# Optimization experiments

Measured on AMD Instinct MI355X. Metric: run time of the kernel, lower is better.

Reference implementation:

```python
import jax, jax.numpy as jnp
from jax import lax

D_MODEL = 2048
BATCH = 8
SEQ = 2048
DEPTH = 4
DEC_BATCH = 8
DEC_SEQ = 16
PAST_LEN = 4096

CHUNK = 64
N_BRANCH = 4
MIX_W = 512
RWKV_HEADS = 8
RWKV_HEAD = 64
W_RANK = 96
A_RANK = 96
G_RANK = 256
GN_EPS = 64e-5
RWKV_COLS = 3 * MIX_W + W_RANK + A_RANK + G_RANK
RWKV_SPLITS = (MIX_W, 2 * MIX_W, 3 * MIX_W, 3 * MIX_W + W_RANK, 3 * MIX_W + W_RANK + A_RANK)
GMLP_CHUNK = 128
GMLP_GROUPS = 8
GMLP_GDIM = MIX_W // GMLP_GROUPS
CONV_W = 31
ATTN_HEADS = 8
ATTN_HEAD = 64
BAND_PAST_CHUNKS = 8
BAND_PAST = BAND_PAST_CHUNKS * CHUNK
REL_CLIP = 128
D_FF = ((8 * D_MODEL // 3 + 255) // 256) * 256
OFF_RWKV = 0
OFF_GMLP = OFF_RWKV + RWKV_COLS
OFF_CONV = OFF_GMLP + 2 * MIX_W
OFF_ATTN = OFF_CONV + 2 * MIX_W
OFF_GATE = OFF_ATTN + 3 * MIX_W
IN_COLS = OFF_GATE + N_BRANCH * D_MODEL


def rms_norm(x, g, eps=1e-6):
    xf = x.astype(jnp.float32)
    y = xf * lax.rsqrt(jnp.mean(xf * xf, -1, keepdims=True) + eps)
    return (y * g.astype(jnp.float32)).astype(x.dtype)


def layer_norm(x, g, b, eps=1e-5):
    xf = x.astype(jnp.float32)
    mu = jnp.mean(xf, -1, keepdims=True)
    var = jnp.mean(jnp.square(xf - mu), -1, keepdims=True)
    y = (xf - mu) * lax.rsqrt(var + eps) * g.astype(jnp.float32) + b.astype(jnp.float32)
    return y.astype(x.dtype)


def wkv7_scan(S0, r, w, k, v, a, b):
    def step(S, inp):
        r_t, w_t, k_t, v_t, a_t, b_t = inp
        sa = jnp.einsum("bhvk,bhk->bhv", S, a_t)
        S = S * w_t[:, :, None, :] + sa[..., None] * b_t[:, :, None, :] + v_t[..., None] * k_t[:, :, None, :]
        return S, jnp.einsum("bhvk,bhk->bhv", S, r_t)
    xs = tuple(jnp.swapaxes(t, 0, 1) for t in (r, w, k, v, a, b))
    S, ys = lax.scan(step, S0, xs)
    return jnp.swapaxes(ys, 0, 1), S


def rwkv_mixer(p, shift_prev, S0, lw):
    B, T, _ = p.shape
    f32 = jnp.float32
    prev = jnp.concatenate([shift_prev[:, None, :].astype(p.dtype), p[:, :-1]], axis=1)
    xs = p.astype(f32) + lw["rwkv_mu"].astype(f32) * (prev.astype(f32) - p.astype(f32))
    r, k, v, wl, al, gl = jnp.split(xs, RWKV_SPLITS, axis=-1)
    log_w = -jax.nn.softplus(-(lw["rwkv_w0"].astype(f32) + jnp.tanh(wl) @ lw["rwkv_w2"].astype(f32))) - 0.5
    decay = jnp.exp(-jnp.exp(log_w))
    a = jax.nn.sigmoid(lw["rwkv_a0"].astype(f32) + al @ lw["rwkv_a2"].astype(f32))
    g = jax.nn.sigmoid(gl) @ lw["rwkv_g2"].astype(f32)
    heads = lambda t: t.reshape(B, T, RWKV_HEADS, RWKV_HEAD)
    kk = heads(k * lw["rwkv_kk"].astype(f32))
    kk = kk * lax.rsqrt(jnp.maximum(jnp.sum(kk * kk, -1, keepdims=True), 1e-24))
    k = k * (1.0 + (a - 1.0) * lw["rwkv_ka"].astype(f32))
    r_h, k_h, v_h, a_h = heads(r), heads(k), heads(v), heads(a)
    y, S = wkv7_scan(S0.astype(f32), r_h, heads(decay), k_h, v_h, -kk, kk * a_h)
    mu_y = jnp.mean(y, -1, keepdims=True)
    var_y = jnp.mean(jnp.square(y - mu_y), -1, keepdims=True)
    y = ((y - mu_y) * lax.rsqrt(var_y + GN_EPS)).reshape(B, T, MIX_W)
    y = y * lw["rwkv_gn_w"].astype(f32) + lw["rwkv_gn_b"].astype(f32)
    bonus = (jnp.sum(r_h * k_h * lw["rwkv_rk"].astype(f32), -1, keepdims=True) * v_h).reshape(B, T, MIX_W)
    o = (y + bonus) * g
    return o.astype(p.dtype), p[:, -1], S.astype(S0.dtype)


def gmlp_mixer(p, lw):
    B, T, _ = p.shape
    u = jax.nn.gelu(p[..., :MIX_W])
    v = layer_norm(jax.nn.gelu(p[..., MIX_W:]), lw["gmlp_ln_w"], lw["gmlp_ln_b"])
    L = min(T, GMLP_CHUNK)
    mask = jnp.tril(jnp.ones((L, L), dtype=bool))
    w_s = jnp.where(mask[None], lw["gmlp_ws"][:, :L, :L], 0)
    vc = v.reshape(B, T // L, L, GMLP_GROUPS, GMLP_GDIM)
    mixed = jnp.einsum("gij,bcjgd->bcigd", w_s, vc) + lw["gmlp_bs"][:, :L].T[None, None, :, :, None]
    return u * mixed.reshape(B, T, MIX_W), v


def conv_mixer(p, conv_prev, lw):
    z = p[..., :MIX_W] * jax.nn.sigmoid(p[..., MIX_W:])
    zp = jnp.concatenate([conv_prev.astype(z.dtype), z], axis=1)
    y = lax.conv_general_dilated(zp, lw["conv_dw"][:, None, :].astype(z.dtype), window_strides=(1,),
                                 padding="VALID", dimension_numbers=("NWC", "WIO", "NWC"),
                                 feature_group_count=MIX_W) + lw["conv_dw_b"].astype(z.dtype)
    y = jax.nn.silu(layer_norm(y, lw["conv_ln_w"], lw["conv_ln_b"]))
    return y, zp[:, -(CONV_W - 1):]


def rel_bias(table, q_off, tq, tk):
    rel = (q_off + jnp.arange(tq))[:, None] - jnp.arange(tk)[None, :]
    return table[:, jnp.clip(rel, -REL_CLIP, REL_CLIP) + REL_CLIP].astype(jnp.float32)


def band_attention_prompt(q, k, v, table):
    B, T, H, Dh = q.shape
    NC = T // CHUNK
    NB = BAND_PAST_CHUNKS + 1
    pad = ((0, 0), (BAND_PAST, 0), (0, 0), (0, 0))
    idx = jnp.arange(NC)[:, None] + jnp.arange(NB)[None, :]
    kb = jnp.pad(k, pad).reshape(B, NC + BAND_PAST_CHUNKS, CHUNK, H, Dh)[:, idx].reshape(B, NC, NB * CHUNK, H, Dh)
    vb = jnp.pad(v, pad).reshape(B, NC + BAND_PAST_CHUNKS, CHUNK, H, Dh)[:, idx].reshape(B, NC, NB * CHUNK, H, Dh)
    qc = q.reshape(B, NC, CHUNK, H, Dh)
    s = jnp.einsum("bcqhd,bckhd->bchqk", qc, kb).astype(jnp.float32) * (Dh ** -0.5)
    s = s + rel_bias(table, BAND_PAST, CHUNK, NB * CHUNK)[None, None]
    valid = (jnp.arange(NC)[:, None] * CHUNK + jnp.arange(NB * CHUNK)[None, :]) >= BAND_PAST
    s = jnp.where(valid[None, :, None, None, :], s, -1e30)
    pr = jax.nn.softmax(s, axis=-1).astype(v.dtype)
    return jnp.einsum("bchqk,bckhd->bcqhd", pr, vb).reshape(B, T, H * Dh)


def band_attention_sample(q, k, v, cache_k, cache_v, table):
    B, T, H, Dh = q.shape
    L = cache_k.shape[1]
    kb = jnp.concatenate([cache_k.astype(k.dtype), k], axis=1)
    vb = jnp.concatenate([cache_v.astype(v.dtype), v], axis=1)
    s = jnp.einsum("bqhd,bkhd->bhqk", q, kb).astype(jnp.float32) * (Dh ** -0.5)
    s = s + rel_bias(table, L, T, L + T)[None]
    pr = jax.nn.softmax(s, axis=-1).astype(v.dtype)
    return jnp.einsum("bhqk,bkhd->bqhd", pr, vb).reshape(B, T, H * Dh)


def hybrid_layer(x, lw, rwkv_shift0, rwkv_S0, conv0, kv_cache):
    B, T, _ = x.shape
    h = rms_norm(x, lw["norm_mix"])
    proj = h @ lw["w_in"]
    o_rwkv, shift_new, S_new = rwkv_mixer(proj[..., OFF_RWKV:OFF_GMLP], rwkv_shift0, rwkv_S0, lw)
    o_gmlp, v_gmlp = gmlp_mixer(proj[..., OFF_GMLP:OFF_CONV], lw)
    o_conv, conv_new = conv_mixer(proj[..., OFF_CONV:OFF_ATTN], conv0, lw)
    qkv = proj[..., OFF_ATTN:OFF_GATE].reshape(B, T, 3, ATTN_HEADS, ATTN_HEAD)
    q, k, v = qkv[:, :, 0], qkv[:, :, 1], qkv[:, :, 2]
    if kv_cache is None:
        o_attn = band_attention_prompt(q, k, v, lw["attn_rel_bias"])
        rows = min(BAND_PAST, T)
        k_new, v_new = k[:, T - rows:], v[:, T - rows:]
    else:
        o_attn = band_attention_sample(q, k, v, kv_cache[0], kv_cache[1], lw["attn_rel_bias"])
        k_new, v_new = k, v
    gates = jax.nn.sigmoid(proj[..., OFF_GATE:])
    branches = (o_rwkv, o_gmlp, o_conv, o_attn)
    merged = gates[..., :D_MODEL] * (branches[0] @ lw["w_branch"][0])
    for n in range(1, N_BRANCH):
        merged = merged + gates[..., n * D_MODEL:(n + 1) * D_MODEL] * (branches[n] @ lw["w_branch"][n])
    x = x + merged @ lw["w_out"]
    h2 = rms_norm(x, lw["norm_ffn"])
    gu = h2 @ lw["w_ffn_in"]
    x = x + (jax.nn.silu(gu[..., :D_FF]) * gu[..., D_FF:]) @ lw["w_ffn_out"]
    return x, (shift_new, S_new, conv_new, k_new, v_new, v_gmlp)


def setup_inputs(seed: int = 0) -> dict:
    key = jax.random.key(seed)
    ks = iter(jax.random.split(key, 40))
    nrm = lambda shape, scale: scale * jax.random.normal(next(ks), shape, jnp.float32)
    uni = lambda shape, lo, hi: jax.random.uniform(next(ks), shape, jnp.float32, lo, hi)
    attn_rows = min(BAND_PAST, PAST_LEN)
    return {
        "x_prompt": nrm((BATCH, SEQ, D_MODEL), 1.0),
        "x_sample": nrm((DEC_BATCH, DEC_SEQ, D_MODEL), 1.0),
        "state_rwkv_shift": nrm((DEPTH, DEC_BATCH, RWKV_COLS), 1.0),
        "state_rwkv_wkv": nrm((DEPTH, DEC_BATCH, RWKV_HEADS, RWKV_HEAD, RWKV_HEAD), 0.5),
        "cache_conv": nrm((DEPTH, DEC_BATCH, CONV_W - 1, MIX_W), 0.5),
        "cache_attn_k": nrm((DEPTH, DEC_BATCH, attn_rows, ATTN_HEADS, ATTN_HEAD), 1.0),
        "cache_attn_v": nrm((DEPTH, DEC_BATCH, attn_rows, ATTN_HEADS, ATTN_HEAD), 1.0),
        "norm_mix": 1.0 + nrm((DEPTH, D_MODEL), 0.02),
        "norm_ffn": 1.0 + nrm((DEPTH, D_MODEL), 0.02),
        "norm_final": 1.0 + nrm((D_MODEL,), 0.02),
        "w_in": nrm((DEPTH, D_MODEL, IN_COLS), D_MODEL ** -0.5),
        "rwkv_mu": uni((DEPTH, RWKV_COLS), 0.0, 1.0),
        "rwkv_w0": uni((DEPTH, MIX_W), -2.5, 1.5),
        "rwkv_w2": nrm((DEPTH, W_RANK, MIX_W), 0.5 * W_RANK ** -0.5),
        "rwkv_a0": nrm((DEPTH, MIX_W), 0.1),
        "rwkv_a2": nrm((DEPTH, A_RANK, MIX_W), 0.5 * A_RANK ** -0.5),
        "rwkv_g2": nrm((DEPTH, G_RANK, MIX_W), G_RANK ** -0.5),
        "rwkv_kk": 0.85 + nrm((DEPTH, MIX_W), 0.02),
        "rwkv_ka": 1.0 + nrm((DEPTH, MIX_W), 0.02),
        "rwkv_rk": nrm((DEPTH, RWKV_HEADS, RWKV_HEAD), 0.1),
        "rwkv_gn_w": 1.0 + nrm((DEPTH, MIX_W), 0.02),
        "rwkv_gn_b": nrm((DEPTH, MIX_W), 0.02),
        "gmlp_ln_w": 1.0 + nrm((DEPTH, MIX_W), 0.02),
        "gmlp_ln_b": nrm((DEPTH, MIX_W), 0.02),
        "gmlp_ws": nrm((DEPTH, GMLP_GROUPS, GMLP_CHUNK, GMLP_CHUNK), 0.5 * GMLP_CHUNK ** -0.5),
        "gmlp_bs": 1.0 + nrm((DEPTH, GMLP_GROUPS, GMLP_CHUNK), 0.1),
        "conv_dw": nrm((DEPTH, CONV_W, MIX_W), CONV_W ** -0.5),
        "conv_dw_b": nrm((DEPTH, MIX_W), 0.02),
        "conv_ln_w": 1.0 + nrm((DEPTH, MIX_W), 0.02),
        "conv_ln_b": nrm((DEPTH, MIX_W), 0.02),
        "attn_rel_bias": nrm((DEPTH, ATTN_HEADS, 2 * REL_CLIP + 1), 0.2),
# ... rest of the reference not shown
```

## Files before the change

kernel.hip:

```cpp
#include <hip/hip_runtime.h>
#include <cstdio>
#include <cstdint>

#define LAS __attribute__((address_space(3)))
typedef unsigned short bf16_t;
typedef short bf16x8 __attribute__((ext_vector_type(8)));
typedef short s16x4 __attribute__((ext_vector_type(4)));
typedef float f32x4 __attribute__((ext_vector_type(4)));
typedef float f32x2 __attribute__((ext_vector_type(2)));
typedef unsigned u32x4 __attribute__((ext_vector_type(4)));
typedef unsigned u32x2 __attribute__((ext_vector_type(2)));

#ifndef ONE_LAUNCH
#define ONE_LAUNCH 1
#endif
#ifndef PHMASK
#define PHMASK 0xFFFFFFFFu
#endif
#define EN(k) (((PHMASK) >> (k)) & 1u)
#ifndef DUPMASK
#define DUPMASK 0u
#endif
#define REP(k) for (int rep_ = 0; rep_ < 1 + (int)(((DUPMASK) >> (k)) & 1u); ++rep_)

// ... 609 lines not shown
#pragma unroll
          for (int sI = 0; sI < 16; ++sI) Tc[sI] = (sI == c16h) ? 1.0f : 0.0f;
#pragma unroll
          for (int m = 0; m < 15; ++m) {
#pragma unroll
              for (int sI = 0; sI <= m; ++sI) Tc[sI] += __int_as_float(__builtin_amdgcn_readlane(__float_as_int(Tc[sI]), m)) * Lf[m]; }
          float xt[8];
#pragma unroll
          for (int e = 0; e < 4; ++e) { xt[e] = qdh == 0 ? Tc[e] : qdh == 1 ? Tc[4 + e] : qdh == 2 ? Tc[8 + e] : Tc[12 + e]; xt[4 + e] = 0.f; }
          *(bf16x8*)(rec + 5 * 1024) = pack_frag(xt); }
        asm volatile("s_waitcnt lgkmcnt(0)" ::: "memory");
#pragma unroll
        for (int kt = 0; kt < 4; ++kt) { const int rowo = (16 * kt + c16h) * 40 + 8 * qdh;
            const u32x2 b4 = *(const LAS u32x2*)(wl + rowo), k4 = *(const LAS u32x2*)(wl + 2560 + rowo), v4 = *(const LAS u32x2*)(wl + 5120 + rowo);
            *(u32x4*)(rec + (7 + kt) * 1024) = (u32x4){b4.x, b4.y, k4.x, k4.y};
            *(u32x2*)(rec - (size_t)lq * 8 + REC_FV + kt * 512) = v4; }
        asm volatile("s_waitcnt lgkmcnt(0)" ::: "memory");
    }
#undef DPP_SHR1
#undef RW_ISSUE
}

__device__ __forceinline__ void rwkv_gate_unit(const Frame& F, int l, int tt, int t_lo, int nt16) {
    asm volatile("s_waitcnt vmcnt(0)" ::: "memory");
    int lane = F.lane;
    asm volatile("" : "+v"(lane));
    const int c16 = lane & 15, qd = lane >> 4;
    const int tok = tt * 16 + c16;
    const bf16_t* prow = WSP(bf16_t, WS_PROJ) + (size_t)tok * NPJ;
    const bool first = tok < NPR ? (tok % SEQ == 0) : ((tok - NPR) % ST == 0);
    const bf16_t* pprev = !first ? prow - NPJ : (tok >= NPR ? WSP(bf16_t, WS_SHS) + ((size_t)l * SB + (tok - NPR) / ST) * 2048 : WSP(bf16_t, WS_ZROW));
    const float* mu = F.in[11] + (size_t)l * RC;
    bf16x8 fg[8];
#pragma unroll
    for (int hb = 0; hb < 2; ++hb) { Sh8 lg[4];
#pragma unroll
      for (int ks = 0; ks < 4; ++ks) lg[ks] = shift8_ld(prow, pprev, mu, 1728 + 32 * (4 * hb + ks) + 8 * qd);
      __builtin_amdgcn_sched_barrier(0); asm volatile("s_waitcnt vmcnt(0)" ::: "memory"); __builtin_amdgcn_sched_barrier(0);
#pragma unroll
      for (int ks = 0; ks < 4; ++ks) { float xs[8]; shift8_do(lg[ks], xs);
#pragma unroll
          for (int e = 0; e < 8; ++e) xs[e] = sigm(xs[e]);
          fg[4 * hb + ks] = pack_frag(xs); }
      __builtin_amdgcn_sched_barrier(0); }
    const bf16_t* G2T = WSP(bf16_t, WS_G2T) + (size_t)l * 512 * 256; bf16_t* GG = WSP(bf16_t, WS_G);
    for (int t16 = t_lo; t16 < t_lo + nt16; t16 += 4) {
        f32x4 accg[4]; bf16x8 bg[4][8];
#pragma unroll
        for (int u = 0; u < 4; ++u) { accg[u] = (f32x4){0.f, 0.f, 0.f, 0.f}; const int n = (t16 + u) * 16 + c16;
#pragma unroll
            for (int ks = 0; ks < 8; ++ks) bg[u][ks] = *(const bf16x8*)(G2T + (size_t)n * 256 + 32 * ks + 8 * qd); }
        __builtin_amdgcn_sched_barrier(0); asm volatile("s_waitcnt vmcnt(0)" ::: "memory"); __builtin_amdgcn_sched_barrier(0);
#pragma unroll
        for (int u = 0; u < 4; ++u)
#pragma unroll
            for (int ks = 0; ks < 8; ++ks) accg[u] = __builtin_amdgcn_mfma_f32_16x16x32_bf16(bg[u][ks], fg[ks], accg[u], 0, 0, 0);
        __builtin_amdgcn_sched_barrier(0);
#pragma unroll
        for (int u = 0; u < 4; ++u) { u32x2 wg; wg.x = pk2(accg[u][0], accg[u][1]); wg.y = pk2(accg[u][2], accg[u][3]); *(u32x2*)(GG + (size_t)tok * 512 + (t16 + u) * 16 + 4 * qd) = wg; }
        __builtin_amdgcn_sched_barrier(0);
    }
}

constexpr int GV_PITCH = 1040;
__device__ __forceinline__ void gmlp_unit(const Frame& F, int l, int unit) {
    asm volatile("s_waitcnt vmcnt(0)" ::: "memory");
    const int lane = F.lane, w = F.wave, c16 = lane & 15, qd = lane >> 4;
    const bool samp = unit >= 128; const int tokbase = samp ? NPR + (unit - 128) * ST : unit * 128, ntok = samp ? ST : 128;
    const bf16_t* PJ = WSP(bf16_t, WS_PROJ);
    const float* lnw = F.in[22] + l * 512; const float* lnb = F.in[23] + l * 512;
    LAS unsigned char* vimg = F.lds;
    { const f32x4 g0 = *(const f32x4*)(lnw + lane * 8), g1 = *(const f32x4*)(lnw + lane * 8 + 4), b0 = *(const f32x4*)(lnb + lane * 8), b1 = *(const f32x4*)(lnb + lane * 8 + 4);
      for (int t4 = w * 16; t4 < w * 16 + 16; t4 += 4) {
        if (t4 < ntok) {
            u32x4 raw[4];
#pragma unroll
            for (int u = 0; u < 4; ++u) raw[u] = *(const u32x4*)(PJ + (size_t)(tokbase + t4 + u) * NPJ + GM_OFF + 512 + lane * 8);
            __builtin_amdgcn_sched_barrier(0);
#pragma unroll
            for (int u = 0; u < 4; ++u) { const int tl = t4 + u;
                float x[8]; unpack8(raw[u], x); float s = 0.f;
#pragma unroll
                for (int e = 0; e < 8; ++e) { x[e] = gelu_t(x[e]); s += x[e]; }
                const float mean = wave_sum(s) * (1.0f / 512.0f); float q = 0.f;
#pragma unroll
                for (int e = 0; e < 8; ++e) { x[e] -= mean; q += x[e] * x[e]; }
                const float rstd = __builtin_amdgcn_rsqf(wave_sum(q) * (1.0f / 512.0f) + 1e-5f);
#pragma unroll
                for (int e = 0; e < 4; ++e) { x[e] = x[e] * rstd * g0[e] + b0[e]; x[4 + e] = x[4 + e] * rstd * g1[e] + b1[e]; }
                u32x4 pk; pk.x = pk2(x[0], x[1]); pk.y = pk2(x[2], x[3]); pk.z = pk2(x[4], x[5]); pk.w = pk2(x[6], x[7]);
                *(LAS u32x4*)(vimg + tl * GV_PITCH + lane * 16) = pk;
                if (samp) { float* o = F.out + O_SGV + (((size_t)l * SB + (unit - 128)) * ST + tl) * 512 + lane * 8; *(f32x4*)o = (f32x4){x[0], x[1], x[2], x[3]}; *(f32x4*)(o + 4) = (f32x4){x[4], x[5], x[6], x[7]}; } }
        } else if (t4 < 32) {
#pragma unroll
            for (int u = 0; u < 4; ++u) *(LAS u32x4*)(vimg + (t4 + u) * GV_PITCH + lane * 16) = (u32x4){0u, 0u, 0u, 0u}; }
      } }
    __syncthreads();
    { const int g = w; const bf16_t* W = WSP(bf16_t, WS_WSB) + ((size_t)l * 8 + g) * 128 * 128; const float* bs = F.in[25] + ((size_t)l * 8 + g) * 128;
      const int nks = samp ? 1 : 4, nit = samp ? 1 : 8;
      bf16x8 vf[4][4];
#pragma unroll
      for (int ks = 0; ks < 4; ++ks)
#pragma unroll
          for (int dt = 0; dt < 4; ++dt) { LAS unsigned char* a = vimg + (32 * ks + 8 * qd + (c16 >> 2)) * GV_PITCH + (g * 64 + 16 * dt + 4 * (c16 & 3)) * 2;
              vf[ks][dt] = cat8(lds_tr(a), lds_tr(a + 4 * GV_PITCH)); }
      for (int it = 0; it < nit; ++it) {
          f32x4 acc[4];
#pragma unroll
          for (int dt = 0; dt < 4; ++dt) acc[dt] = (f32x4){0.f, 0.f, 0.f, 0.f};
#pragma unroll
          for (int ks = 0; ks < 4; ++ks) if (ks < nks && ks <= (it >> 1)) { const bf16x8 wf = *(const bf16x8*)(W + (size_t)(16 * it + c16) * 128 + 32 * ks + 8 * qd);
#pragma unroll
              for (int dt = 0; dt < 4; ++dt) acc[dt] = __builtin_amdgcn_mfma_f32_16x16x32_bf16(vf[ks][dt], wf, acc[dt], 0, 0, 0); }
          const int tok = tokbase + 16 * it + c16; const float bsv = bs[16 * it + c16];
#pragma unroll
          for (int dt = 0; dt < 4; ++dt) { const int ch = g * 64 + 16 * dt + 4 * qd; const u32x2 uw = *(const u32x2*)(PJ + (size_t)tok * NPJ + GM_OFF + ch);
              const float u0 = gelu_t(bflo(uw.x)), u1 = gelu_t(bfhi(uw.x)), u2 = gelu_t(bflo(uw.y)), u3 = gelu_t(bfhi(uw.y));
              u32x2 o; o.x = pk2(u0 * (acc[dt][0] + bsv), u1 * (acc[dt][1] + bsv)); o.y = pk2(u2 * (acc[dt][2] + bsv), u3 * (acc[dt][3] + bsv));
              *(u32x2*)(WSP(bf16_t, WS_OCAT) + (size_t)tok * DM + 512 + ch) = o; }
      } }
    __syncthreads();
}

__device__ __forceinline__ void conv_unit(const Frame& F, int l, int unit) {
    const int c = F.tid, lane = F.lane, w = F.wave;
    const bool samp = unit >= 256; const int b = samp ? unit - 256 : unit >> 5, t0 = samp ? 0 : (unit & 31) * 64, nsub = samp ? 1 : 4;
    const int tokbase = samp ? NPR + b * ST : b * SEQ;
    const bf16_t* PJ = WSP(bf16_t, WS_PROJ) + CV_OFF;
    LAS float* ybuf = (LAS float*)F.lds;
    LAS float* stats = (LAS float*)(F.lds + 32768);
    float dw[31];
#pragma unroll
    for (int k = 0; k < 31; ++k) dw[k] = F.in[26][((size_t)l * 31 + k) * 512 + c];
    const float bias = F.in[27][l * 512 + c], lw = F.in[28][l * 512 + c], lb = F.in[29][l * 512 + c];
    float win[46];
    asm volatile("s_waitcnt vmcnt(0)" ::: "memory");
    if (samp) {
#pragma unroll
        for (int j = 0; j < 30; ++j) win[j] = F.in[4][(((size_t)l * SB + b) * 30 + j) * 512 + c];
    } else if (t0 > 0) {
#pragma unroll
        for (int hb = 0; hb < 2; ++hb) { bf16_t hv[15], hg[15];
#pragma unroll
            for (int j = 0; j < 15; ++j) { const bf16_t* pr = PJ + (size_t)(tokbase + t0 - 30 + 15 * hb + j) * NPJ; hv[j] = pr[c]; hg[j] = pr[512 + c]; }
            __builtin_amdgcn_sched_barrier(0);
#pragma unroll
            for (int j = 0; j < 15; ++j) win[15 * hb + j] = bf1(hv[j]) * sigm(bf1(hg[j]));
            __builtin_amdgcn_sched_barrier(0); }
    } else {
#pragma unroll
        for (int j = 0; j < 30; ++j) win[j] = 0.f;
    }
    __builtin_amdgcn_sched_barrier(0);
    for (int sub = 0; sub < nsub; ++sub) {
        const int tb = tokbase + t0 + sub * 16;
        asm volatile("s_waitcnt vmcnt(0)" ::: "memory");
        { bf16_t zv[16], zg[16];
#pragma unroll
          for (int i = 0; i < 16; ++i) { const bf16_t* pr = PJ + (size_t)(tb + i) * NPJ; zv[i] = pr[c]; zg[i] = pr[512 + c]; }
          __builtin_amdgcn_sched_barrier(0);
#pragma unroll
          for (int i = 0; i < 16; ++i) win[30 + i] = bf1(zv[i]) * sigm(bf1(zg[i])); }
        float y[16];
#pragma unroll
        for (int i = 0; i < 16; ++i) { float a = bias;
#pragma unroll
            for (int k = 0; k < 31; ++k) a += win[i + k] * dw[k];
            y[i] = a; ybuf[i * 512 + c] = a; }
        if (samp || (t0 == SEQ - 64 && sub == 3)) { float* so = F.out + (samp ? O_SCV : O_PCV) + ((size_t)l * 8 + b) * 30 * 512 + c;
#pragma unroll
            for (int j = 0; j < 30; ++j) so[(size_t)j * 512] = win[16 + j]; }
        __syncthreads();
#pragma unroll
        for (int r = 0; r < 2; ++r) { const int i = 2 * w + r; float v[8]; float s = 0.f;
#pragma unroll
            for (int e = 0; e < 8; ++e) { v[e] = ybuf[i * 512 + e * 64 + lane]; s += v[e]; }
            const float mean = wave_sum(s) * (1.0f / 512.0f); float q = 0.f;
#pragma unroll
            for (int e = 0; e < 8; ++e) { const float d = v[e] - mean; q += d * d; }
            const float rstd = __builtin_amdgcn_rsqf(wave_sum(q) * (1.0f / 512.0f) + 1e-5f);
            if (lane == 0) { stats[2 * i] = mean; stats[2 * i + 1] = rstd; } }
        __syncthreads();
#pragma unroll
        for (int i = 0; i < 16; ++i) { const float o = (y[i] - stats[2 * i]) * stats[2 * i + 1] * lw + lb; const float sv = o * sigm(o);
            WSP(bf16_t, WS_OCAT)[(size_t)(tb + i) * DM + 1024 + c] = (bf16_t)(pk2(sv, 0.f) & 0xffffu); }
        __syncthreads();
#pragma unroll
        for (int j = 0; j < 30; ++j) win[j] = win[j + 16];
    }
}

constexpr int AV_PITCH = 144;
__device__ __forceinline__ void attn_ldk(bf16x8 (&kf)[8], const bf16_t* kA, size_t strideA, const bf16_t* kB, size_t strideB, int split, int bc, int g_hi, int c16, int qd) {
#pragma unroll
    for (int kt = 0; kt < 4; ++kt) { int g = bc * 4 + kt; g = g < g_hi ? g : g_hi - 1;
        const bf16_t* kr = g < split ? kA + (size_t)(16 * g + c16) * strideA : kB + (size_t)(16 * (g - split) + c16) * strideB;
        kf[2 * kt] = *(const bf16x8*)(kr + 8 * qd); kf[2 * kt + 1] = *(const bf16x8*)(kr + 32 + 8 * qd); }
}
__device__ __forceinline__ void attn_wave_unit(const Frame& F, const bf16_t* qrowA  , const bf16_t* qrowB, const bf16_t* kA, size_t strideA, const bf16_t* kB, size_t strideB, int split,
                                               int g_lo, int g_hi, int qiA  , int qiB, const LAS float* table  , LAS unsigned char* vimg, int vrow0, bf16_t* orowA, bf16_t* orowB) {
    asm volatile("s_waitcnt vmcnt(0)" ::: "memory");
    const int lane = F.lane, c16 = lane & 15, qd = lane >> 4;
    bf16x8 q0[2], q1[2];
    q0[0] = *(const bf16x8*)(qrowA + 8 * qd); q1[0] = *(const bf16x8*)(qrowA + 32 + 8 * qd); q0[1] = *(const bf16x8*)(qrowB + 8 * qd); q1[1] = *(const bf16x8*)(qrowB + 32 + 8 * qd);
    const int qi[2] = {qiA, qiB};
    float mx[2] = {-1e30f, -1e30f}, sum[2] = {0.f, 0.f};
    const float tconst = table[256];
    f32x4 o[2][4];
#pragma unroll
    for (int t = 0; t < 2; ++t)
#pragma unroll
        for (int dt = 0; dt < 4; ++dt) o[t][dt] = (f32x4){0.f, 0.f, 0.f, 0.f};
    bf16x8 kf[8];
    attn_ldk(kf, kA, strideA, kB, strideB, split, g_lo >> 2, g_hi, c16, qd);
    for (int bc = g_lo >> 2; bc < 9; ++bc) {
        bf16x8 kn[8];
        attn_ldk(kn, kA, strideA, kB, strideB, split, bc + 1 < 9 ? bc + 1 : bc, g_hi, c16, qd);
        f32x4 s[2][4]; float cm[2] = {-1e30f, -1e30f};
#pragma unroll
        for (int kt = 0; kt < 4; ++kt) { const int g = bc * 4 + kt;
#pragma unroll
            for (int t = 0; t < 2; ++t) {
                f32x4 a = (f32x4){0.f, 0.f, 0.f, 0.f};
                a = __builtin_amdgcn_mfma_f32_16x16x32_bf16(kf[2 * kt], q0[t], a, 0, 0, 0); a = __builtin_amdgcn_mfma_f32_16x16x32_bf16(kf[2 * kt + 1], q1[t], a, 0, 0, 0);
#pragma unroll
                for (int e = 0; e < 4; ++e) { float bias = tconst; if (bc >= 6) { const int rel = 512 + qi[t] - (16 * g + 4 * qd + e); bias = table[(rel > 128 ? 128 : rel) + 128]; }
                    a[e] = g < g_hi ? a[e] * 0.125f + bias : -1e30f; cm[t] = fmaxf(cm[t], a[e]); }
                s[t][kt] = a; }
        }
#pragma unroll
        for (int t = 0; t < 2; ++t) {
            float c = cm[t]; c = fmaxf(c, __shfl_xor(c, 16)); c = fmaxf(c, __shfl_xor(c, 32));
            const float mn = fmaxf(mx[t], c), alpha = fexp(mx[t] - mn); mx[t] = mn; sum[t] *= alpha;
#pragma unroll
            for (int dt = 0; dt < 4; ++dt) o[t][dt] *= alpha; }
#pragma unroll
        for (int pp = 0; pp < 2; ++pp) {
            bf16x8 pf[2];
#pragma unroll
            for (int t = 0; t < 2; ++t) { float p[8];
#pragma unroll
                for (int e = 0; e < 4; ++e) { p[e] = fexp(s[t][2 * pp][e] - mx[t]); p[4 + e] = fexp(s[t][2 * pp + 1][e] - mx[t]); sum[t] += p[e] + p[4 + e]; }
                pf[t] = pack_frag(p); }
            LAS unsigned char* a = vimg + (vrow0 + 64 * bc + 32 * pp + 4 * qd + (c16 >> 2)) * AV_PITCH + 8 * (c16 & 3);
#pragma unroll
            for (int dt = 0; dt < 4; ++dt) { const bf16x8 vf = cat8(lds_tr(a + dt * 32), lds_tr(a + 16 * AV_PITCH + dt * 32));
                o[0][dt] = __builtin_amdgcn_mfma_f32_16x16x32_bf16(vf, pf[0], o[0][dt], 0, 0, 0); o[1][dt] = __builtin_amdgcn_mfma_f32_16x16x32_bf16(vf, pf[1], o[1][dt], 0, 0, 0); }
        }
#pragma unroll
        for (int i = 0; i < 8; ++i) kf[i] = kn[i];
    }
#pragma unroll
    for (int t = 0; t < 2; ++t) { float sm = sum[t]; sm += __shfl_xor(sm, 16); sm += __shfl_xor(sm, 32);
        const float inv = frcp(sm); bf16_t* orow = t == 0 ? orowA : orowB;
#pragma unroll
        for (int dt = 0; dt < 4; ++dt) { u32x2 wv; wv.x = pk2(o[t][dt][0] * inv, o[t][dt][1] * inv); wv.y = pk2(o[t][dt][2] * inv, o[t][dt][3] * inv); *(u32x2*)(orow + 16 * dt + 4 * qd) = wv; } }
}
constexpr int ATBL_OFF = 1024 * AV_PITCH;
__device__ __forceinline__ void attn_jobs(const Frame& F, int l) {
    const int lane = F.lane, w = F.wave, c16 = lane & 15;
    const bf16_t* PJ = WSP(bf16_t, WS_PROJ) + AT_OFF; bf16_t* OC = WSP(bf16_t, WS_OCAT) + 1536;
    LAS unsigned char* vimg = F.lds; LAS float* tbl = (LAS float*)(F.lds + ATBL_OFF);
    for (int slot = 0; slot < 2; ++slot) {
        const bool prompt = slot == 0; const int job = prompt ? F.c : F.G - 1 - F.c;
        if (job >= (prompt ? 256 : 64)) continue;
        const int b = prompt ? job >> 5 : job >> 3, h = prompt ? (job >> 2) & 7 : job & 7, seg = job & 3;
        if (F.tid < 257) tbl[F.tid] = F.in[30][((size_t)l * 8 + h) * 257 + F.tid];
        const bf16_t* CK = WSP(bf16_t, WS_CK) + ((size_t)l * SB + b) * 512 * 512 + h * 64; const bf16_t* CV = WSP(bf16_t, WS_CVV) + ((size_t)l * SB + b) * 512 * 512 + h * 64;
        if (prompt) {
            for (int it = 0; it < 16; it += 8) { u32x4 v[8];
#pragma unroll
                for (int j = 0; j < 8; ++j) { const int pc = F.tid + (it + j) * NTHR, row = pc >> 3, part = pc & 7, pos = (8 * seg - 8) * 64 + row;
                    v[j] = *(const u32x4*)(PJ + (size_t)(b * SEQ + (pos < 0 ? 0 : pos)) * NPJ + 1024 + h * 64 + part * 8); }
                __builtin_amdgcn_sched_barrier(0);
#pragma unroll
                for (int j = 0; j < 8; ++j) { const int pc = F.tid + (it + j) * NTHR, row = pc >> 3, part = pc & 7; *(LAS u32x4*)(vimg + row * AV_PITCH + part * 16) = v[j]; }
                __builtin_amdgcn_sched_barrier(0); }
        } else {
            for (int pc = F.tid; pc < 576 * 8; pc += NTHR) { const int row = pc >> 3, part = pc & 7; u32x4 v = (u32x4){0u, 0u, 0u, 0u};
                if (row < 512) v = *(const u32x4*)(CV + (size_t)row * 512 + part * 8); else if (row < 528) v = *(const u32x4*)(PJ + (size_t)(NPR + b * ST + row - 512) * NPJ + 1024 + h * 64 + part * 8);
                *(LAS u32x4*)(vimg + row * AV_PITCH + part * 16) = v; }
        }
        __syncthreads();
        const int nr = prompt ? 2 : 1;
        for (int r = 0; r < nr; ++r) {
            if (prompt || w == 0) {
                const int id = r * 8 + w, qc = id >> 1, qtA = 2 * (id & 1), qtB = prompt ? qtA + 1 : qtA, chunk = 8 * seg + qc;
                const int qtokA = prompt ? b * SEQ + chunk * 64 + qtA * 16 + c16 : NPR + b * ST + c16, qtokB = prompt ? qtokA + 16 : qtokA;
                const int pos0 = chunk * 64 - 512;
                const bf16_t* kA = prompt ? PJ + (ptrdiff_t)(b * SEQ + pos0) * NPJ + 512 + h * 64 : CK;
                const bf16_t* kB = PJ + (size_t)(NPR + b * ST) * NPJ + 512 + h * 64;
                attn_wave_unit(F, PJ + (size_t)qtokA * NPJ + h * 64, PJ + (size_t)qtokB * NPJ + h * 64, kA, prompt ? (size_t)NPJ : (size_t)512, kB, NPJ, prompt ? 36 : 32, prompt ? (pos0 < 0 ? (-pos0) / 16 : 0) : 0, prompt ? 36 : 33,
                               prompt ? qtA * 16 + c16 : c16, prompt ? qtB * 16 + c16 : c16, tbl, vimg, prompt ? qc * 64 : 0, OC + (size_t)qtokA * DM + h * 64, OC + (size_t)qtokB * DM + h * 64);
            }
        }
        __syncthreads();
    }
}

__device__ __forceinline__ void state_copies(const Frame& F, int l) {
    const size_t gt = (size_t)F.c * NTHR + F.tid, gs = (size_t)F.G * NTHR;
    const bf16_t* PJ = WSP(bf16_t, WS_PROJ);
    for (size_t i = gt; i < 16 * 248; i += gs) { const int s = (int)(i / 248), c8 = (int)(i % 248) * 8; const int tok = s < 8 ? s * SEQ + SEQ - 1 : NPR + (s - 8) * ST + ST - 1;
        float f[8]; unpack8(*(const u32x4*)(PJ + (size_t)tok * NPJ + c8), f); float* o = F.out + (s < 8 ? O_PSH : O_SSH) + ((size_t)l * 8 + (s & 7)) * RC + c8;
        *(f32x4*)o = (f32x4){f[0], f[1], f[2], f[3]}; *(f32x4*)(o + 4) = (f32x4){f[4], f[5], f[6], f[7]}; }
    for (size_t i = gt; i < (size_t)8 * 512 * 128; i += gs) { const int c8 = (int)(i & 127) * 8, r = (int)((i >> 7) & 511), b = (int)(i >> 16); const int tok = b * SEQ + SEQ - 512 + r;
        float f[8]; unpack8(*(const u32x4*)(PJ + (size_t)tok * NPJ + AT_OFF + 512 + c8), f);
        float* o = F.out + (c8 < 512 ? O_PK : O_PV) + (((size_t)l * NB + b) * 512 + r) * 512 + (c8 & 511);
        *(f32x4*)o = (f32x4){f[0], f[1], f[2], f[3]}; *(f32x4*)(o + 4) = (f32x4){f[4], f[5], f[6], f[7]}; }
    for (size_t i = gt; i < (size_t)NSA * 128; i += gs) { const int c8 = (int)(i & 127) * 8, r = (int)(i >> 7); const int tok = NPR + r;
        float f[8]; unpack8(*(const u32x4*)(PJ + (size_t)tok * NPJ + AT_OFF + 512 + c8), f);
        float* o = F.out + (c8 < 512 ? O_SK : O_SV) + ((size_t)l * NSA + r) * 512 + (c8 & 511);
        *(f32x4*)o = (f32x4){f[0], f[1], f[2], f[3]}; *(f32x4*)(o + 4) = (f32x4){f[4], f[5], f[6], f[7]}; }
}

__device__ __forceinline__ void ph_mixers(const Frame& F, int l) {
    REP(12) attn_jobs(F, l);
    REP(14) for (int u = F.c; u < 256 + 8; u += F.G) conv_unit(F, l, u);
    REP(15) { const int si = F.gw - 100 * NWAVE;
              for (int k = 0; k < 2; ++k) { int tt = -1, lo = 0, n = 0;
                  if (k == 0) { if (F.gw < (NPR / 16) * 2) { tt = F.gw >> 1; lo = 4 * (F.gw & 1); n = 4; } } else if (si >= 0 && si < 64) { tt = NPR / 16 + (si >> 3); lo = si & 7; n = 1; }
                  if (tt >= 0) rwkv_prep_unit(F, l, tt, lo, n); }
              for (int k = 0; k < 2; ++k) { int tt = -1, lo = 0, n = 0;
                  if (k == 0) { if (F.gw < (NPR / 16) * 2) { tt = F.gw >> 1; lo = 16 * (F.gw & 1); n = 16; } } else if (si >= 64 && si < 128) { tt = NPR / 16 + ((si - 64) >> 3); lo = 4 * (si & 7); n = 4; }
                  if (tt >= 0) rwkv_gate_unit(F, l, tt, lo, n); } }
    REP(16) state_copies(F, l);
}

constexpr int SG = 5;
__device__ __forceinline__ void scan_block(const Frame& F, int tokbase, int nchunk, int h, const float* S0, float* Sout, float* Y) {
    const int lane = F.lane, w = F.wave, fr = lane & 15, fq = lane >> 4, rt = w & 3, row = 16 * rt + fr;
    const bool cons = w < 4;
#define SCAN_BAR() do { asm volatile("" ::: "memory"); __builtin_amdgcn_s_barrier(); asm volatile("" ::: "memory"); } while (0)
    f32x4 ST[4];
#pragma unroll
    for (int kt = 0; kt < 4; ++kt) ST[kt] = (cons && S0) ? *(const f32x4*)(S0 + row * 64 + 16 * kt + 4 * fq) : (f32x4){0.f, 0.f, 0.f, 0.f};
    const unsigned char* rec0 = F.ws + WS_REC + ((size_t)(tokbase / 16) * 8 + h) * REC_BYTES;
    const int ngroup = (nchunk + SG - 1) / SG;
#define SCAN_FILL(g_) do { const int g0_ = (g_) * SG, nck_ = nchunk - g0_ < SG ? nchunk - g0_ : SG; \
        for (int p_ = w - 4; p_ < nck_ * 14; p_ += 4) { const int ci_ = p_ / 14, pi_ = p_ - 14 * ci_; \
            __builtin_amdgcn_global_load_lds((const unsigned*)(rec0 + (size_t)(g0_ + ci_) * 8 * REC_BYTES + pi_ * 1024 + lane * 16), (LAS unsigned*)(F.lds + ((g_) & 1) * (SG * REC_BYTES) + ci_ * REC_BYTES + pi_ * 1024), 16, 0, 0); } } while (0)
    if (!cons) { SCAN_FILL(0); asm volatile("s_waitcnt vmcnt(0)" ::: "memory"); }
    SCAN_BAR();
    for (int g = 0; g < ngroup; ++g) {
        if (!cons) { if (g + 1 < ngroup) SCAN_FILL(g + 1); asm volatile("s_waitcnt vmcnt(0)" ::: "memory"); }
        else {
            const int g0 = g * SG, nck = nchunk - g0 < SG ? nchunk - g0 : SG;
            for (int ci = 0; ci < nck; ++ci) {
                LAS unsigned char* base = F.lds + (g & 1) * (SG * REC_BYTES) + ci * REC_BYTES;
                bf16x8 f[11];
#pragma unroll
                for (int i = 0; i < 11; ++i) f[i] = *(const LAS bf16x8*)(base + i * 1024 + lane * 16);
                const u32x2 fv = *(const LAS u32x2*)(base + REC_FV + rt * 512 + lane * 8);
                f32x4 gg[4];
#pragma unroll
                for (int kt = 0; kt < 4; ++kt) gg[kt] = *(const LAS f32x4*)(base + REC_G16 + (16 * kt + 4 * fq) * 4);
                bf16x8 sb[2];
#pragma unroll
                for (int ks = 0; ks < 2; ++ks) { const float x[8] = {ST[2 * ks][0], ST[2 * ks][1], ST[2 * ks][2], ST[2 * ks][3], ST[2 * ks + 1][0], ST[2 * ks + 1][1], ST[2 * ks + 1][2], ST[2 * ks + 1][3]}; sb[ks] = pack_frag(x); }
                const bf16x8 vB = __builtin_bit_cast(bf16x8, (u32x4){fv.x, fv.y, 0u, 0u});
                f32x4 aP = (f32x4){0.f, 0.f, 0.f, 0.f};
                aP = __builtin_amdgcn_mfma_f32_16x16x32_bf16(f[0], sb[0], aP, 0, 0, 0); aP = __builtin_amdgcn_mfma_f32_16x16x32_bf16(f[1], sb[1], aP, 0, 0, 0); aP = __builtin_amdgcn_mfma_f32_16x16x32_bf16(f[4], vB, aP, 0, 0, 0);
                const bf16x8 pB = __builtin_bit_cast(bf16x8, (u32x4){pk2(aP[0], aP[1]), pk2(aP[2], aP[3]), 0u, 0u});
                f32x4 aU = (f32x4){0.f, 0.f, 0.f, 0.f};
                aU = __builtin_amdgcn_mfma_f32_16x16x32_bf16(f[5], pB, aU, 0, 0, 0);
                const bf16x8 uvB = __builtin_bit_cast(bf16x8, (u32x4){pk2(aU[0], aU[1]), pk2(aU[2], aU[3]), fv.x, fv.y});
                f32x4 aY = (f32x4){0.f, 0.f, 0.f, 0.f};
                aY = __builtin_amdgcn_mfma_f32_16x16x32_bf16(f[2], sb[0], aY, 0, 0, 0); aY = __builtin_amdgcn_mfma_f32_16x16x32_bf16(f[3], sb[1], aY, 0, 0, 0); aY = __builtin_amdgcn_mfma_f32_16x16x32_bf16(f[6], uvB, aY, 0, 0, 0);
                float* yp = Y + (size_t)(tokbase + 16 * (g0 + ci) + 4 * fq) * 512 + h * 64 + row;
#pragma unroll
                for (int j = 0; j < 4; ++j) yp[(size_t)j * 512] = aY[j];
#pragma unroll
                for (int kt = 0; kt < 4; ++kt) { ST[kt] = __builtin_amdgcn_mfma_f32_16x16x32_bf16(f[7 + kt], uvB, ST[kt], 0, 0, 0); ST[kt] *= gg[kt]; }
            }
        }
        SCAN_BAR();
    }
    if (cons) {
#pragma unroll
        for (int kt = 0; kt < 4; ++kt) *(f32x4*)(Sout + row * 64 + 16 * kt + 4 * fq) = ST[kt]; }
#undef SCAN_FILL
#undef SCAN_BAR
}
__device__ __forceinline__ void ph_scan(const Frame& F, int l) {
    float* Y = WSP(float, WS_Y);
    for (int item = F.c; item < 128; item += F.G) {
        const bool pr = item < 64; const int bh = item & 63, b = bh >> 3, h = bh & 7;
        const size_t so = (((size_t)l * 8 + b) * 8 + h) * 4096;
        scan_block(F, pr ? b * SEQ : NPR + b * ST, pr ? SEQ / 16 : 1, h, pr ? nullptr : F.in[3] + so, F.out + (pr ? O_PWKV : O_SWKV) + so, Y);
    }
}

__device__ __forceinline__ void ph_finish(const Frame& F, int l) {
    const float* Y = WSP(float, WS_Y); const bf16_t* V = (const bf16_t*)(WSP(float, WS_SCAN) + 3 * (size_t)MR * 512); const bf16_t* GG = WSP(bf16_t, WS_G);     const float* BON = WSP(float, WS_BON);
    const float* gnw = F.in[20] + l * 512; const float* gnb = F.in[21] + l * 512;
    const int l16 = F.lane & 15, sub = F.lane >> 4;
    for (int it = F.gw; it < MR * 8 / 4; it += F.G * NWAVE) {
        const int idx = it * 4 + sub, tok = idx >> 3, hd = idx & 7, col = hd * 64 + 4 * l16;
        const f32x4 y = *(const f32x4*)(Y + (size_t)tok * 512 + col);
        const float mean = row16_sum(y[0] + y[1] + y[2] + y[3]) * (1.0f / 64.0f);
        const f32x4 d = y - mean;
        const float var = row16_sum(d[0] * d[0] + d[1] * d[1] + d[2] * d[2] + d[3] * d[3]) * (1.0f / 64.0f);
        const float rstd = __builtin_amdgcn_rsqf(var + 64e-5f);
        const f32x4 gw4 = *(const f32x4*)(gnw + col), gb4 = *(const f32x4*)(gnb + col), v4 = ({ const u32x2 t_ = *(const u32x2*)(V + (size_t)tok * 512 + col); (f32x4){bflo(t_.x), bfhi(t_.x), bflo(t_.y), bfhi(t_.y)}; }), g4 = ({ const u32x2 t_ = *(const u32x2*)(GG + (size_t)tok * 512 + col); (f32x4){bflo(t_.x), bfhi(t_.x), bflo(t_.y), bfhi(t_.y)}; });
        const float bon = BON[(size_t)tok * 8 + hd];
        const f32x4 o = (d * rstd * gw4 + gb4 + bon * v4) * g4;
        u32x2 w; w.x = pk2(o[0], o[1]); w.y = pk2(o[2], o[3]);
        *(u32x2*)(WSP(bf16_t, WS_OCAT) + (size_t)tok * DM + col) = w;
    }
}

template <bool DUAL, int STEPS>
__device__ __forceinline__ void skinny_trip(const bf16_t* __restrict__ wrow, const bf16_t* __restrict__ arow, const int K, const int ks, f32x4 (&acc)[4], f32x4 (&acc2)[4]) {
    bf16x8 wf[STEPS], wf2[STEPS], af[STEPS][4];
#pragma unroll
    for (int u = 0; u < STEPS; ++u) { wf[u] = *(const bf16x8*)(wrow + 32 * (ks + u)); if (DUAL) wf2[u] = *(const bf16x8*)(wrow + (size_t)128 * K + 32 * (ks + u));
#pragma unroll
        for (int rt = 0; rt < 4; ++rt) af[u][rt] = *(const bf16x8*)(arow + (size_t)rt * 16 * K + 32 * (ks + u)); }
    __builtin_amdgcn_sched_barrier(0);
#pragma unroll
    for (int u = 0; u < STEPS; ++u)
#pragma unroll
        for (int rt = 0; rt < 4; ++rt) { acc[rt] = __builtin_amdgcn_mfma_f32_16x16x32_bf16(wf[u], af[u][rt], acc[rt], 0, 0, 0);
            if (DUAL) acc2[rt] = __builtin_amdgcn_mfma_f32_16x16x32_bf16(wf2[u], af[u][rt], acc2[rt], 0, 0, 0); }
    __builtin_amdgcn_sched_barrier(0);
}
__device__ __forceinline__ void skinny_gemm(const Frame& F, const int MODE, const bf16_t* __restrict__ A, const bf16_t* __restrict__ Wt, const int K, const int nslices) {
    const int lane = F.lane, w = F.wave, c16 = lane & 15, qd = lane >> 4;
    LAS f32x4* red = (LAS f32x4*)F.lds;
    const int kw = K / 8, nks = kw / 32;
    for (int item = F.c; item < 2 * nslices; item += F.G) {
        const int sl = item >> 1, rh = item & 1, n0 = sl * 16;
        const bf16_t* wrow = Wt + (size_t)(MODE == 2 ? 256 * (n0 >> 7) + (n0 & 127) + c16 : n0 + c16) * K + w * kw + 8 * qd;
        const bf16_t* arow = A + (size_t)(NPR + rh * 64 + c16) * K + w * kw + 8 * qd;
// ... 99 lines not shown
```

Baseline: 10.08 ms.

## Prefetch conv inputs, use exp2 softmax, batch decode V-cache loads

Software-pipelines the depthwise conv loop so the next 16-row z/gate block is loaded while the current block is convolved. Switches attention softmax to base-2 exponentials by folding log2(e) into the score scale and the bias table, removing a multiply per exp. Replaces the strided decode V-image copy loop with an unrolled batch of 9 independent 16-byte loads followed by LDS stores, so more loads are in flight. Costs extra registers for the prefetch buffers, which could reduce occupancy.

```diff
diff --git a/kernel.hip b/kernel.hip
--- a/kernel.hip
+++ b/kernel.hip
@@ -785,15 +785,20 @@
         for (int j = 0; j < 30; ++j) win[j] = 0.f;
     }
     __builtin_amdgcn_sched_barrier(0);
+    bf16_t zv[16], zg[16];
+#pragma unroll
+    for (int i = 0; i < 16; ++i) { const bf16_t* pr = PJ + (size_t)(tokbase + t0 + i) * NPJ; zv[i] = pr[c]; zg[i] = pr[512 + c]; }
+    __builtin_amdgcn_sched_barrier(0);
     for (int sub = 0; sub < nsub; ++sub) {
         const int tb = tokbase + t0 + sub * 16;
         asm volatile("s_waitcnt vmcnt(0)" ::: "memory");
-        { bf16_t zv[16], zg[16];
-#pragma unroll
-          for (int i = 0; i < 16; ++i) { const bf16_t* pr = PJ + (size_t)(tb + i) * NPJ; zv[i] = pr[c]; zg[i] = pr[512 + c]; }
-          __builtin_amdgcn_sched_barrier(0);
-#pragma unroll
-          for (int i = 0; i < 16; ++i) win[30 + i] = bf1(zv[i]) * sigm(bf1(zg[i])); }
+#pragma unroll
+        for (int i = 0; i < 16; ++i) win[30 + i] = bf1(zv[i]) * sigm(bf1(zg[i]));
+        __builtin_amdgcn_sched_barrier(0);
+        if (sub + 1 < nsub) {
+#pragma unroll
+            for (int i = 0; i < 16; ++i) { const bf16_t* pr = PJ + (size_t)(tb + 16 + i) * NPJ; zv[i] = pr[c]; zg[i] = pr[512 + c]; } }
+        __builtin_amdgcn_sched_barrier(0);
         float y[16];
 #pragma unroll
         for (int i = 0; i < 16; ++i) { float a = bias;
@@ -858,13 +863,13 @@
                 a = __builtin_amdgcn_mfma_f32_16x16x32_bf16(kf[2 * kt], q0[t], a, 0, 0, 0); a = __builtin_amdgcn_mfma_f32_16x16x32_bf16(kf[2 * kt + 1], q1[t], a, 0, 0, 0);
 #pragma unroll
                 for (int e = 0; e < 4; ++e) { float bias = tconst; if (bc >= 6) { const int rel = 512 + qi[t] - (16 * g + 4 * qd + e); bias = table[(rel > 128 ? 128 : rel) + 128]; }
-                    a[e] = g < g_hi ? a[e] * 0.125f + bias : -1e30f; cm[t] = fmaxf(cm[t], a[e]); }
+                    a[e] = g < g_hi ? a[e] * (0.125f * 1.44269504089f) + bias : -1e30f; cm[t] = fmaxf(cm[t], a[e]); }
                 s[t][kt] = a; }
         }
 #pragma unroll
         for (int t = 0; t < 2; ++t) {
             float c = cm[t]; c = fmaxf(c, __shfl_xor(c, 16)); c = fmaxf(c, __shfl_xor(c, 32));
-            const float mn = fmaxf(mx[t], c), alpha = fexp(mx[t] - mn); mx[t] = mn; sum[t] *= alpha;
+            const float mn = fmaxf(mx[t], c), alpha = __builtin_amdgcn_exp2f(mx[t] - mn); mx[t] = mn; sum[t] *= alpha;
 #pragma unroll
             for (int dt = 0; dt < 4; ++dt) o[t][dt] *= alpha; }
 #pragma unroll
@@ -873,7 +878,7 @@
 #pragma unroll
             for (int t = 0; t < 2; ++t) { float p[8];
 #pragma unroll
-                for (int e = 0; e < 4; ++e) { p[e] = fexp(s[t][2 * pp][e] - mx[t]); p[4 + e] = fexp(s[t][2 * pp + 1][e] - mx[t]); sum[t] += p[e] + p[4 + e]; }
+                for (int e = 0; e < 4; ++e) { p[e] = __builtin_amdgcn_exp2f(s[t][2 * pp][e] - mx[t]); p[4 + e] = __builtin_amdgcn_exp2f(s[t][2 * pp + 1][e] - mx[t]); sum[t] += p[e] + p[4 + e]; }
                 pf[t] = pack_frag(p); }
             LAS unsigned char* a = vimg + (vrow0 + 64 * bc + 32 * pp + 4 * qd + (c16 >> 2)) * AV_PITCH + 8 * (c16 & 3);
 #pragma unroll
@@ -898,7 +903,7 @@
         const bool prompt = slot == 0; const int job = prompt ? F.c : F.G - 1 - F.c;
         if (job >= (prompt ? 256 : 64)) continue;
         const int b = prompt ? job >> 5 : job >> 3, h = prompt ? (job >> 2) & 7 : job & 7, seg = job & 3;
-        if (F.tid < 257) tbl[F.tid] = F.in[30][((size_t)l * 8 + h) * 257 + F.tid];
+        if (F.tid < 257) tbl[F.tid] = F.in[30][((size_t)l * 8 + h) * 257 + F.tid] * 1.44269504089f;
         const bf16_t* CK = WSP(bf16_t, WS_CK) + ((size_t)l * SB + b) * 512 * 512 + h * 64; const bf16_t* CV = WSP(bf16_t, WS_CVV) + ((size_t)l * SB + b) * 512 * 512 + h * 64;
         if (prompt) {
             for (int it = 0; it < 16; it += 8) { u32x4 v[8];
@@ -910,9 +915,15 @@
                 for (int j = 0; j < 8; ++j) { const int pc = F.tid + (it + j) * NTHR, row = pc >> 3, part = pc & 7; *(LAS u32x4*)(vimg + row * AV_PITCH + part * 16) = v[j]; }
                 __builtin_amdgcn_sched_barrier(0); }
         } else {
-            for (int pc = F.tid; pc < 576 * 8; pc += NTHR) { const int row = pc >> 3, part = pc & 7; u32x4 v = (u32x4){0u, 0u, 0u, 0u};
-                if (row < 512) v = *(const u32x4*)(CV + (size_t)row * 512 + part * 8); else if (row < 528) v = *(const u32x4*)(PJ + (size_t)(NPR + b * ST + row - 512) * NPJ + 1024 + h * 64 + part * 8);
-                *(LAS u32x4*)(vimg + row * AV_PITCH + part * 16) = v; }
+            u32x4 v[9];
+#pragma unroll
+            for (int j = 0; j < 9; ++j) { const int pc = F.tid + j * NTHR, row = pc >> 3, part = pc & 7;
+                const bf16_t* src = row < 512 ? CV + (size_t)row * 512 + part * 8 : PJ + (size_t)(NPR + b * ST + (row < 528 ? row - 512 : 0)) * NPJ + 1024 + h * 64 + part * 8;
+                v[j] = *(const u32x4*)src; if (row >= 528) v[j] = (u32x4){0u, 0u, 0u, 0u}; }
+            __builtin_amdgcn_sched_barrier(0);
+#pragma unroll
+            for (int j = 0; j < 9; ++j) { const int pc = F.tid + j * NTHR, row = pc >> 3, part = pc & 7; *(LAS u32x4*)(vimg + row * AV_PITCH + part * 16) = v[j]; }
+            __builtin_amdgcn_sched_barrier(0);
         }
         __syncthreads();
         const int nr = prompt ? 2 : 1;
```

Measured after the change: 9.984 ms. About the same (-1.0%).
